# Kernel tuning notes

Hardware: AMD Instinct MI355X
Metric: run time of the kernel (lower is better)

## Reference

```python
"""Hybrid decoder block: parallel Mamba-2 SSD and S5 head groups sharing one input and one output projection, followed by a squared-ReLU MLP, with 16 Hymba-style meta tokens prepended.

Inputs: x (BATCH, SEQ, D_MODEL) float32, meta_tokens (N_META, D_MODEL), per-layer parameters stacked on a leading DEPTH axis, final norm gain (D_MODEL,).
Output: (BATCH, SEQ, D_MODEL).
"""
import math
import jax, jax.numpy as jnp
from jax import lax

D_MODEL = 1024
BATCH = 2
SEQ = 8192
DEPTH = 1

N_META = 16
D_MIX = 2 * D_MODEL
D_SSD = D_MIX // 2
SSD_HEAD_DIM = 64
SSD_HEADS = D_SSD // SSD_HEAD_DIM
SSD_GROUPS = 2
SSD_HEADS_PER_GROUP = SSD_HEADS // SSD_GROUPS
SSD_STATE = 128
SSD_CONV = 4
SSD_CHUNK = 256
D_XBC = D_SSD + 2 * SSD_GROUPS * SSD_STATE
D_S5 = D_MIX - D_SSD
S5_GROUP_WIDTH = 16
S5_GROUPS = D_S5 // S5_GROUP_WIDTH
S5_STATE = 64
D_FF = 4 * D_MODEL
D_IN_PROJ = D_SSD + D_XBC + SSD_HEADS + D_S5
NORM_EPS = 1e-5
DT_MIN = 0.001
DT_MAX = 0.1


def _rmsnorm(x, g):
    xf = x.astype(jnp.float32)
    y = xf * lax.rsqrt(jnp.mean(xf * xf, axis=-1, keepdims=True) + NORM_EPS)
    return (y * g.astype(jnp.float32)).astype(x.dtype)


def _causal_depthwise_conv(x, w, b):
    k, c = w.shape
    y = lax.conv_general_dilated(x, w[:, None, :].astype(x.dtype), window_strides=(1,), padding=[(k - 1, 0)], dimension_numbers=('NWC', 'WIO', 'NWC'), feature_group_count=c)
    return y + b.astype(x.dtype)


def _ssd_mixer(xbc, dt_raw, z, dt_bias, a_log, d_skip, g_norm):
    bsz, length, _ = xbc.shape
    f32 = jnp.float32
    xbc = xbc.astype(f32)
    x_in = xbc[..., :D_SSD]
    b_in = xbc[..., D_SSD:D_SSD + SSD_GROUPS * SSD_STATE]
    c_in = xbc[..., D_SSD + SSD_GROUPS * SSD_STATE:]
    dt = jax.nn.softplus(dt_raw.astype(f32) + dt_bias.astype(f32))
    front = SSD_CHUNK - N_META
    n_real_chunks = -(-(length - N_META) // SSD_CHUNK)
    total = SSD_CHUNK * (1 + n_real_chunks)
    back = total - front - length
    pad = lambda t: jnp.pad(t, ((0, 0), (front, back), (0, 0)))
    n_chunks = total // SSD_CHUNK
    shp = (bsz, n_chunks, SSD_CHUNK, SSD_GROUPS)
    xc = pad(x_in).reshape(shp + (SSD_HEADS_PER_GROUP, SSD_HEAD_DIM))
    bc = pad(b_in).reshape(shp + (SSD_STATE,))
    cc = pad(c_in).reshape(shp + (SSD_STATE,))
    dtc = pad(dt).reshape(shp + (SSD_HEADS_PER_GROUP,))
    a = -jnp.exp(a_log.astype(f32)).reshape(SSD_GROUPS, SSD_HEADS_PER_GROUP)
    a_cs = jnp.cumsum(dtc * a, axis=2)
    xdt = xc * dtc[..., None]
    causal = jnp.tril(jnp.ones((SSD_CHUNK, SSD_CHUNK), dtype=bool))[:, :, None, None]
    seg = a_cs[:, :, :, None] - a_cs[:, :, None, :]
    decay = jnp.exp(jnp.where(causal, seg, -jnp.inf))
    cb = jnp.einsum('bclgn,bcsgn->bclsg', cc, bc)
    y_diag = jnp.einsum('bclsg,bclsgr,bcsgrp->bclgrp', cb, decay, xdt)
    decay_to_end = jnp.exp(a_cs[:, :, -1:] - a_cs)
    chunk_states = jnp.einsum('bclgn,bclgr,bclgrp->bcgrpn', bc, decay_to_end, xdt)
    chunk_decay = jnp.exp(a_cs[:, :, -1])

    def step(state, inp):
        dec, st = inp
        return state * dec[..., None, None] + st, state

    init = jnp.zeros((bsz, SSD_GROUPS, SSD_HEADS_PER_GROUP, SSD_HEAD_DIM, SSD_STATE), f32)
    _, prev = lax.scan(step, init, (jnp.moveaxis(chunk_decay, 1, 0), jnp.moveaxis(chunk_states, 1, 0)))
    prev = jnp.moveaxis(prev, 0, 1)
    y_off = jnp.einsum('bclgn,bcgrpn,bclgr->bclgrp', cc, prev, jnp.exp(a_cs))
    d = d_skip.astype(f32).reshape(SSD_GROUPS, SSD_HEADS_PER_GROUP, 1)
    y = (y_diag + y_off + xc * d).reshape(bsz, total, D_SSD)[:, front:front + length]
    y = y * jax.nn.silu(z.astype(f32))
    return _rmsnorm(y, g_norm)


def _s5_mixer(u, lam_re, lam_im, log_step, b_re, b_im, c_re, c_im, d_skip, w_glu, b_glu, g_norm):
    bsz, length, _ = u.shape
    f32 = jnp.float32
    u = u.astype(f32).reshape(bsz, length, S5_GROUPS, S5_GROUP_WIDTH)
    lr = lam_re.astype(f32)
    li = lam_im.astype(f32)
    step = jnp.exp(log_step.astype(f32))[:, None]
    mag = jnp.exp(lr * step)
    ab_re = mag * jnp.cos(li * step)
    ab_im = mag * jnp.sin(li * step)
    den = lr * lr + li * li
    coef_re = ((ab_re - 1.0) * lr + ab_im * li) / den
    coef_im = (ab_im * lr - (ab_re - 1.0) * li) / den
    br = b_re.astype(f32)
    bi = b_im.astype(f32)
    bb_re = coef_re[..., None] * br - coef_im[..., None] * bi
    bb_im = coef_re[..., None] * bi + coef_im[..., None] * br
    bu_re = jnp.einsum('blgh,gph->blgp', u, bb_re)
    bu_im = jnp.einsum('blgh,gph->blgp', u, bb_im)
    a_re = jnp.broadcast_to(ab_re, (1, length) + ab_re.shape)
    a_im = jnp.broadcast_to(ab_im, (1, length) + ab_im.shape)

    def combine(e_i, e_j):
        ar_i, ai_i, br_i, bi_i = e_i
        ar_j, ai_j, br_j, bi_j = e_j
        return (ar_j * ar_i - ai_j * ai_i,
                ar_j * ai_i + ai_j * ar_i,
                ar_j * br_i - ai_j * bi_i + br_j,
                ar_j * bi_i + ai_j * br_i + bi_j)

    _, _, s_re, s_im = lax.associative_scan(combine, (a_re, a_im, bu_re, bu_im), axis=1)
    y = (jnp.einsum('blgp,ghp->blgh', s_re, c_re.astype(f32))
         - jnp.einsum('blgp,ghp->blgh', s_im, c_im.astype(f32))
         + u * d_skip.astype(f32))
    y = jax.nn.gelu(y.reshape(bsz, length, D_S5), approximate=False)
    v = y @ w_glu.astype(f32) + b_glu.astype(f32)
    y = v[..., :D_S5] * jax.nn.sigmoid(v[..., D_S5:])
    return _rmsnorm(y, g_norm)


def setup_inputs(seed: int = 0) -> dict:
    key = jax.random.key(seed)
    ks = jax.random.split(key, 32)
    f32 = jnp.float32
    nrm = lambda k, s, sc: jax.random.normal(k, s, f32) * sc
    gain = lambda k, s: 1.0 + 0.01 * jax.random.normal(k, s, f32)
    dt = jnp.exp(jax.random.uniform(ks[6], (DEPTH, SSD_HEADS), f32) * (math.log(DT_MAX) - math.log(DT_MIN)) + math.log(DT_MIN))
    dt = jnp.maximum(dt, 1e-4)
    dt_bias = dt + jnp.log(-jnp.expm1(-dt))
    n_idx = jnp.arange(S5_STATE, dtype=f32)
    return {
        'x': nrm(ks[0], (BATCH, SEQ, D_MODEL), 1.0),
        'meta_tokens': nrm(ks[1], (N_META, D_MODEL), 1.0),
        'g_mix': gain(ks[2], (DEPTH, D_MODEL)),
        'w_in': nrm(ks[3], (DEPTH, D_MODEL, D_IN_PROJ), D_MODEL ** -0.5),
        'conv_w': nrm(ks[4], (DEPTH, SSD_CONV, D_XBC), SSD_CONV ** -0.5),
        'conv_b': nrm(ks[5], (DEPTH, D_XBC), 0.01),
        'dt_bias': dt_bias,
        'a_log': jnp.log(jax.random.uniform(ks[7], (DEPTH, SSD_HEADS), f32, 1.0, 16.0)),
        'd_ssd': gain(ks[8], (DEPTH, SSD_HEADS)),
        'g_ssd': gain(ks[9], (DEPTH, D_SSD)),
        'lam_re': -0.5 + nrm(ks[10], (DEPTH, S5_GROUPS, S5_STATE), 0.01),
        'lam_im': math.pi * n_idx + nrm(ks[11], (DEPTH, S5_GROUPS, S5_STATE), 0.01),
        'log_step': jax.random.uniform(ks[12], (DEPTH, S5_GROUPS), f32, math.log(DT_MIN), math.log(DT_MAX)),
        'b_re': nrm(ks[13], (DEPTH, S5_GROUPS, S5_STATE, S5_GROUP_WIDTH), (2 * S5_GROUP_WIDTH) ** -0.5),
        'b_im': nrm(ks[14], (DEPTH, S5_GROUPS, S5_STATE, S5_GROUP_WIDTH), (2 * S5_GROUP_WIDTH) ** -0.5),
        'c_re': nrm(ks[15], (DEPTH, S5_GROUPS, S5_GROUP_WIDTH, S5_STATE), S5_STATE ** -0.5),
        'c_im': nrm(ks[16], (DEPTH, S5_GROUPS, S5_GROUP_WIDTH, S5_STATE), S5_STATE ** -0.5),
        'd_s5': nrm(ks[17], (DEPTH, S5_GROUPS, S5_GROUP_WIDTH), 1.0),
        'w_glu': nrm(ks[18], (DEPTH, D_S5, 2 * D_S5), D_S5 ** -0.5),
        'b_glu': nrm(ks[19], (DEPTH, 2 * D_S5), 0.01),
        'g_s5': gain(ks[20], (DEPTH, D_S5)),
        'w_out': nrm(ks[21], (DEPTH, D_MIX, D_MODEL), D_MIX ** -0.5),
        'g_mlp': gain(ks[22], (DEPTH, D_MODEL)),
        'w_up': nrm(ks[23], (DEPTH, D_MODEL, D_FF), D_MODEL ** -0.5),
        'w_down': nrm(ks[24], (DEPTH, D_FF, D_MODEL), D_FF ** -0.5),
        'g_final': gain(ks[25], (D_MODEL,)),
    }


def reference(x, meta_tokens, g_mix, w_in, conv_w, conv_b, dt_bias, a_log, d_ssd, g_ssd, lam_re, lam_im, log_step, b_re, b_im, c_re, c_im, d_s5, w_glu, b_glu, g_s5, w_out, g_mlp, w_up, w_down, g_final):
    bsz = x.shape[0]
    meta = jnp.broadcast_to(meta_tokens.astype(x.dtype)[None], (bsz, N_META, D_MODEL))
    h = jnp.concatenate([meta, x], axis=1)
    o_xbc = D_SSD
    o_dt = D_SSD + D_XBC
    o_u = o_dt + SSD_HEADS
    for layer in range(DEPTH):
        n = _rmsnorm(h, g_mix[layer])
        proj = n @ w_in[layer]
        z = proj[..., :o_xbc]
        xbc = jax.nn.silu(_causal_depthwise_conv(proj[..., o_xbc:o_dt], conv_w[layer], conv_b[layer]))
        dt_raw = proj[..., o_dt:o_u]
        u = proj[..., o_u:]
        y_ssd = _ssd_mixer(xbc, dt_raw, z, dt_bias[layer], a_log[layer], d_ssd[layer], g_ssd[layer])
        y_s5 = _s5_mixer(u, lam_re[layer], lam_im[layer], log_step[layer], b_re[layer], b_im[layer], c_re[layer], c_im[layer], d_s5[layer], w_glu[layer], b_glu[layer], g_s5[layer])
        mix = jnp.concatenate([y_ssd.astype(h.dtype), y_s5.astype(h.dtype)], axis=-1)
        h = h + mix @ w_out[layer]
        m = _rmsnorm(h, g_mlp[layer]) @ w_up[layer]
        h = h + jnp.square(jax.nn.relu(m)) @ w_down[layer]
    return _rmsnorm(h, g_final)[:, N_META:].astype(x.dtype)
```

## Files before the change

### kernel.hip

```cpp
#include <hip/hip_runtime.h>
#include <cstdio>
#include <cstdint>
namespace pg8 {
#define PG8_LAS __attribute__((address_space(3)))
typedef unsigned short bf16_t;
typedef short bf16x8 __attribute__((ext_vector_type(8)));
typedef float f32x4 __attribute__((ext_vector_type(4)));
typedef unsigned u32x4 __attribute__((ext_vector_type(4)));
constexpr int BM = 256, BK = 64, HALF = 128, HTB = HALF * BK * 2  , STAGE_BYTES = 8 * HTB, NXCD = 8, WGM = 8;

__host__ __device__ __forceinline__ int lds_byte(int r, int c) { const int st = (r >> 4) * 2 + (c >> 5), rr = r & 15, cc = c & 31, ob = rr * 64 + cc * 2; return st * 1024 + (ob ^ (((ob >> 9) & 1) << 5)); }
__host__ __device__ __forceinline__ void stage_rc(int b, int& R, int& C) { const int st = b / 1024, sb = b % 1024, swz = sb ^ (((sb >> 9) & 1) << 5); R = (st >> 1) * 16 + swz / 64; C = (st & 1) * 32 + (swz % 64) / 2; }
__host__ __device__ __forceinline__ int perm32(int rho) { const int n = rho >> 4, i = rho & 15; return 8 * (i >> 2) + 4 * n + (i & 3); }

struct Unit { int pm, pn, g, par, kh; };
struct Gemm { const bf16_t* A; const bf16_t* Bt; int M, N, K, lda, ldb; size_t gsA, gsB; size_t khA = 0, khB = 0; };

struct StaticOrder {
    int nM, nN, nwg, G, c;
    __host__ __device__ void init(int M, int N, int G_, int c_) { nM = M / BM; nN = N / BM; nwg = nM * nN; G = G_; c = c_; }
    __host__ __device__ bool next(int i, Unit& u) const {
        const long L = (long)i * G + c; if (L >= nwg) return false;
        int wgid = (int)L; { const int q = nwg / NXCD, r = nwg % NXCD, xcd = wgid % NXCD, off = wgid / NXCD; wgid = (xcd < r ? xcd * (q + 1) : r * (q + 1) + (xcd - r) * q) + off; }
        const int nig = WGM * nN, gid = wgid / nig, fm = gid * WGM, gsz = (nM - fm) < WGM ? (nM - fm) : WGM;
// ... 367 lines not shown
typedef unsigned short bf16;
typedef unsigned v4u __attribute__((ext_vector_type(4)));
typedef unsigned v2u __attribute__((ext_vector_type(2)));
typedef float f32x4 __attribute__((ext_vector_type(4)));
typedef float f32x2 __attribute__((ext_vector_type(2)));
typedef short bf16x8 __attribute__((ext_vector_type(8)));

constexpr int NT = 512, NWAVES = 8;
constexpr int MR = 16384, MP = 16640;
constexpr int NIN = 3840;
constexpr int NQ = 65;
constexpr float EPS = 1e-5f;
constexpr size_t MiB = 1u << 20;
constexpr size_t WS_SS    = 0;
constexpr size_t WS_DEC   = 256 * 1024;
constexpr size_t WS_A1    = 288 * 1024;
constexpr size_t WS_A16   = 320 * 1024;
constexpr size_t WS_BAR   = 384 * 1024;
constexpr size_t WS_BBAR  = 512 * 1024;
constexpr size_t WS_UMETA = 1 * MiB;
constexpr size_t WS_DTRAW = 1 * MiB + 512 * 1024;
constexpr size_t WS_DT    = 2 * MiB + 640 * 1024;
constexpr size_t WS_ACS   = 254 * MiB + 512 * 1024;
static_assert(WS_DTRAW + 16640 * 16 * 4 <= WS_DT && WS_DT + 65 * 16 * 256 * 4 <= 4 * MiB && WS_ACS + 65 * 16 * 256 * 4 <= 256 * MiB, "smalls");
constexpr size_t WS_WGLU  = 4 * MiB;
constexpr size_t WS_TB5   = 8 * MiB;
constexpr size_t WS_TE5   = 20 * MiB;
constexpr size_t WS_WIN   = 28 * MiB;
constexpr size_t WS_PREV  = 20 * MiB;
constexpr size_t WS_WOUT  = 8 * MiB, WS_WUP = 12 * MiB, WS_WDN = 20 * MiB;
constexpr size_t WS_MIX   = 36 * MiB;
constexpr size_t WS_UA    = 100 * MiB;
constexpr size_t WS_XBCP  = 148 * MiB;
constexpr size_t WS_SEND  = 148 * MiB;
constexpr size_t WS_ST    = 180 * MiB;
constexpr size_t WS_Y5    = 148 * MiB;
constexpr size_t WS_XN    = 197 * MiB;
constexpr size_t WS_XF    = 197 * MiB;
constexpr size_t WS_H1B   = 197 * MiB;
constexpr size_t WS_CT    = 230 * MiB;
constexpr size_t WS_BTK   = WS_CT + 65 * 65536 * 2;
constexpr size_t WS_BF    = WS_BTK + 65 * 65536 * 2;
constexpr size_t WS_HB    = 36 * MiB;
static_assert(WS_BF + 65 * 65536 * 2 <= WS_ACS, "ws");
constexpr int LDS_BYTES = 155648;

__device__ __forceinline__ unsigned f2bf(float f) { unsigned u = __builtin_bit_cast(unsigned, f); return (u + 0x7fffu + ((u >> 16) & 1u)) >> 16; }
__device__ __forceinline__ unsigned pk2(float lo, float hi) { unsigned r; asm("v_cvt_pk_bf16_f32 %0, %1, %2" : "=v"(r) : "v"(lo), "v"(hi)); return r; }
__device__ __forceinline__ float bf2f(unsigned short h) { return __builtin_bit_cast(float, (unsigned)h << 16); }
__device__ __forceinline__ float bflo(unsigned w) { return __builtin_bit_cast(float, w << 16); }
__device__ __forceinline__ float bfhi(unsigned w) { return __builtin_bit_cast(float, w & 0xffff0000u); }
__device__ __forceinline__ float ex2(float x) { return __builtin_amdgcn_exp2f(x); }
__device__ __forceinline__ float expf_(float x) { return __builtin_amdgcn_exp2f(1.44269504f * x); }
__device__ __forceinline__ float wave_sum(float v) {
#pragma unroll
    for (int o = 1; o < 64; o <<= 1) v += __shfl_xor(v, o);
    return v;
}

#define LAS __attribute__((address_space(3)))
#define XB_TMO      128
#define XB_XCNT(j)  (256  + 64 * (j))
#define XB_XSUB(j)  (1280 + 64 * (j))
#define XB_XGEN(j)  (2304 + 64 * (j))
#define XB_TOP      3328
#define XB_TOPGEN   3392
#define XCD_BAR_WORDS 3456
#define XB_SPIN_CAP (1u << 18)

__device__ __forceinline__ unsigned xb_ld(unsigned* p)              { return __hip_atomic_load(p, __ATOMIC_RELAXED, __HIP_MEMORY_SCOPE_AGENT); }
__device__ __forceinline__ unsigned xb_add(unsigned* p, unsigned v) { return __hip_atomic_fetch_add(p, v, __ATOMIC_RELAXED, __HIP_MEMORY_SCOPE_AGENT); }
__device__ __forceinline__ unsigned xb_xcc_id() { return (unsigned)__builtin_amdgcn_s_getreg((3 << 11) | 20) & 0xFu; }
#define XB_SPIN(cond, bar) do { unsigned _sp = 0; while (cond) { __builtin_amdgcn_s_sleep(1); \
    if ((++_sp & 255u) == 0u) { if (xb_ld(&(bar)[XB_TMO])) break; if (_sp > XB_SPIN_CAP) { atomicAdd(&(bar)[XB_TMO], 1u); break; } } } } while (0)

struct XcdBarrier {
    unsigned* bar; unsigned x;
    volatile LAS unsigned* st;
};

__device__ __forceinline__ XcdBarrier xcd_barrier_post(unsigned* bar, volatile LAS unsigned* st) {
    XcdBarrier b; b.bar = bar; b.x = xb_xcc_id(); b.st = st;
    if (threadIdx.x == 0) (void)xb_add(&bar[XB_XCNT(b.x)], 1u);
    return b;
}
__device__ __forceinline__ void xcd_barrier_complete(unsigned* bar, unsigned x, unsigned& nloc, unsigned& nx) {
    const unsigned G = gridDim.x * gridDim.y * gridDim.z;
    unsigned sum, cnt, mine, sp = 0u;
    for (;;) {
        sum = 0u; cnt = 0u; mine = 0u;
#pragma unroll
        for (unsigned j = 0; j < 16; ++j) { const unsigned c = xb_ld(&bar[XB_XCNT(j)]); sum += c; cnt += (c > 0u) ? 1u : 0u; mine = (j == x) ? c : mine; }
        if (sum == G) break;
        __builtin_amdgcn_s_sleep(1);
        if ((++sp & 255u) == 0u) { if (xb_ld(&bar[XB_TMO])) break; if (sp > XB_SPIN_CAP) { atomicAdd(&bar[XB_TMO], 1u); break; } }
    }
    nloc = mine > 0u ? mine : 1u; nx = cnt > 0u ? cnt : 1u;
}

__device__ __forceinline__ void xcd_barrier(const XcdBarrier& b) {
    asm volatile("s_waitcnt vmcnt(0)" ::: "memory");
    __syncthreads();
    if (threadIdx.x == 0) {
        unsigned* bar = b.bar;
        __builtin_amdgcn_s_waitcnt(0);
        unsigned nloc = b.st[0], nx = b.st[1];
        if (nloc == 0u) { xcd_barrier_complete(bar, b.x, nloc, nx); b.st[0] = nloc; b.st[1] = nx; }
        const unsigned old = xb_add(&bar[XB_XSUB(b.x)], 1u);
        const unsigned gen = old / nloc;
        if (old + 1u == (gen + 1u) * nloc) {
            __builtin_amdgcn_fence(__ATOMIC_RELEASE, "agent");
            asm volatile("s_waitcnt vmcnt(0)" ::: "memory");
            const unsigned og = xb_add(&bar[XB_TOP], 1u);
            const unsigned tg = og / nx;
            if (og + 1u == (tg + 1u) * nx) xb_add(&bar[XB_TOPGEN], 1u);
            else XB_SPIN(xb_ld(&bar[XB_TOPGEN]) == tg, bar);
            __builtin_amdgcn_fence(__ATOMIC_ACQUIRE, "agent");
            xb_add(&bar[XB_XGEN(b.x)], 1u);
            asm volatile("s_waitcnt vmcnt(0)" ::: "memory");
        } else {
            XB_SPIN(xb_ld(&bar[XB_XGEN(b.x)]) == gen, bar);
            __builtin_amdgcn_fence(__ATOMIC_ACQUIRE, "agent");
            asm volatile("s_waitcnt vmcnt(0)" ::: "memory");
        }
    }
    __syncthreads();
}

struct Args {
    const float* in[26]; float* out; unsigned char* ws; int ph_lo, ph_hi;
};
enum { I_X = 0, I_META, I_GMIX, I_WIN, I_CONVW, I_CONVB, I_DTB, I_ALOG, I_DSSD, I_GSSD, I_LRE, I_LIM, I_LSTEP, I_BRE, I_BIM, I_CRE, I_CIM, I_DS5, I_WGLU, I_BGLU, I_GS5, I_WOUT, I_GMLP, I_WUP, I_WDN, I_GFIN };

template <int MODE> __device__ __forceinline__ int colmap(int j) {
    if (MODE == 1) { if (j < 2560) return j; if (j < 3584) return j + 16; if (j < 3600) return j - 1024; return -1; }
    if (MODE == 2) { const int pn = j >> 8, r = j & 255; return r < 128 ? pn * 128 + r : 1024 + pn * 128 + (r - 128); }
    return j;
}
template <int MODE> __device__ __forceinline__ void transpose_item(const float* W, int K, int N, bf16* WT, const float* ks0, const float* ks1, float* scr, int item, int nblk, int lane) {
    const int kb = item / nblk, nb = item % nblk, k0 = 64 * kb, n0 = 32 * nb;
    const int src = colmap<MODE>(n0 + (lane & 31));
#pragma unroll
    for (int i = 0; i < 32; ++i) { const int kk = 2 * i + (lane >> 5); const int k = k0 + kk;
        float v = src >= 0 ? W[(size_t)k * N + src] : 0.f;
        if (ks0) v *= (k < 1024 ? ks0[k] : ks1[k - 1024]);
        scr[kk * 33 + (lane & 31)] = v; }
    asm volatile("s_waitcnt lgkmcnt(0)" ::: "memory");
    const int c = lane & 7;
#pragma unroll
    for (int j = 0; j < 4; ++j) { const int n = (lane >> 3) + 8 * j; const float* s = scr + (8 * c) * 33 + n;
        v4u o; o.x = pk2(s[0 * 33], s[1 * 33]); o.y = pk2(s[2 * 33], s[3 * 33]); o.z = pk2(s[4 * 33], s[5 * 33]); o.w = pk2(s[6 * 33], s[7 * 33]);
        *(v4u*)(WT + (size_t)(n0 + n) * K + k0 + 8 * c) = o; }
    asm volatile("s_waitcnt lgkmcnt(0)" ::: "memory");
}

__device__ __forceinline__ void sincos_d(double th, float& sn, float& cs) {
    const double k = rint(th * 0.15915494309189535); const double r = fma(-k, 6.283185307179586, th);
    const double t = r * 0.125, t2 = t * t;
    double s = t * (1.0 + t2 * (-1.0 / 6 + t2 * (1.0 / 120 + t2 * (-1.0 / 5040 + t2 * (1.0 / 362880 + t2 * (-1.0 / 39916800))))));
    double c = 1.0 + t2 * (-0.5 + t2 * (1.0 / 24 + t2 * (-1.0 / 720 + t2 * (1.0 / 40320 + t2 * (-1.0 / 3628800 + t2 * (1.0 / 479001600))))));
#pragma unroll
    for (int i = 0; i < 3; ++i) { const double s2 = 2.0 * s * c, c2 = 1.0 - 2.0 * s * s; s = s2; c = c2; }
    sn = (float)s; cs = (float)c;
}

__device__ __forceinline__ void s5_tables(const Args& a, int g, unsigned char* lds, int tid) {
    f32x2* pw = (f32x2*)lds;
    f32x2* Cc = pw + 17 * 64;
    f32x2* Bb = Cc + 16 * 64;
    float* Kt = (float*)(Bb + 64 * 16);
    unsigned char* ws = a.ws;
    if (tid < 64) {
        const int p = tid; const float lr = a.in[I_LRE][g * 64 + p], li = a.in[I_LIM][g * 64 + p]; const float st = expf(a.in[I_LSTEP][g]);
        float are = 1.f, aim = 0.f;
        for (int tau = 0; tau <= 16; ++tau) {
            const float mag = expf(lr * st * (float)tau); float sn, cs; sincos_d((double)li * (double)st * (double)tau, sn, cs);
            pw[tau * 64 + p] = (f32x2){mag * cs, mag * sn};
            if (tau == 1) { are = mag * cs; aim = mag * sn; ((f32x2*)(ws + WS_A1))[g * 64 + p] = (f32x2){are, aim}; }
            if (tau == 16) ((f32x2*)(ws + WS_A16))[g * 64 + p] = (f32x2){mag * cs, mag * sn};
        }
        const float den = lr * lr + li * li;
        const float cre = ((are - 1.0f) * lr + aim * li) / den, cim = (aim * lr - (are - 1.0f) * li) / den;
        f32x4 brv[4], biv[4];
#pragma unroll
        for (int h4 = 0; h4 < 4; ++h4) { brv[h4] = *(const f32x4*)(a.in[I_BRE] + (g * 64 + p) * 16 + 4 * h4); biv[h4] = *(const f32x4*)(a.in[I_BIM] + (g * 64 + p) * 16 + 4 * h4); }
#pragma unroll
        for (int h = 0; h < 16; ++h) { const float br = brv[h >> 2][h & 3], bi = biv[h >> 2][h & 3];
            const f32x2 v = (f32x2){cre * br - cim * bi, cre * bi + cim * br}; Bb[p * 16 + h] = v; ((f32x2*)(ws + WS_BBAR))[(g * 64 + p) * 16 + h] = v; }
    }
    for (int e = tid; e < 1024; e += NT) Cc[e] = (f32x2){a.in[I_CRE][g * 1024 + e], a.in[I_CIM][g * 1024 + e]};
    __syncthreads();
    {
        const int tau = tid >> 5, h = (tid >> 1) & 15, h0 = (tid & 1) * 8; float acc[8];
#pragma unroll
        for (int j = 0; j < 8; ++j) acc[j] = 0.f;
        for (int p = 0; p < 64; ++p) { const f32x2 c = Cc[h * 64 + p], w = pw[tau * 64 + p]; const float tr = c.x * w.x - c.y * w.y, ti = c.x * w.y + c.y * w.x;
#pragma unroll
            for (int j = 0; j < 8; ++j) { const f32x2 b = Bb[p * 16 + h0 + j]; acc[j] += tr * b.x - ti * b.y; } }
        if (tau == 0) {
#pragma unroll
            for (int j = 0; j < 8; ++j) if (h0 + j == h) acc[j] += a.in[I_DS5][g * 16 + h];
        }
#pragma unroll
        for (int j = 0; j < 8; ++j) Kt[(tau * 16 + h) * 16 + h0 + j] = acc[j];
    }
    __syncthreads();
    bf16* TB = (bf16*)(ws + WS_TB5) + (size_t)g * 256 * 384;
    for (int pc = tid; pc < 256 * 48; pc += NT) {
        const int row = pc / 48, c8 = (pc % 48) * 8, t = row >> 4, h = row & 15; float v[8];
        if (c8 < 256) { const int s = c8 >> 4, h0 = c8 & 15;
#pragma unroll
            for (int j = 0; j < 8; ++j) v[j] = s <= t ? Kt[((t - s) * 16 + h) * 16 + h0 + j] : 0.f;
        } else { const int p0 = (c8 - 256) >> 1;
#pragma unroll
            for (int j = 0; j < 4; ++j) { const f32x2 c = Cc[h * 64 + p0 + j], w = pw[(t + 1) * 64 + p0 + j]; v[2 * j] = c.x * w.x - c.y * w.y; v[2 * j + 1] = -(c.x * w.y + c.y * w.x); }
        }
        v4u o; o.x = pk2(v[0], v[1]); o.y = pk2(v[2], v[3]); o.z = pk2(v[4], v[5]); o.w = pk2(v[6], v[7]);
        *(v4u*)(TB + (size_t)row * 384 + c8) = o;
    }
    bf16* TE = (bf16*)(ws + WS_TE5) + (size_t)g * 256 * 256;
    for (int pc = tid; pc < 256 * 32; pc += NT) {
        const int row = pc >> 5, c8 = (pc & 31) * 8; float v[8];
        if (row < 128) { const int p = row >> 1, ri = row & 1, s = c8 >> 4, h0 = c8 & 15; const f32x2 w = pw[(15 - s) * 64 + p];
#pragma unroll
            for (int j = 0; j < 8; ++j) { const f32x2 b = Bb[p * 16 + h0 + j]; v[j] = ri ? (w.x * b.y + w.y * b.x) : (w.x * b.x - w.y * b.y); }
        } else {
#pragma unroll
            for (int j = 0; j < 8; ++j) v[j] = 0.f;
        }
        v4u o; o.x = pk2(v[0], v[1]); o.y = pk2(v[2], v[3]); o.z = pk2(v[4], v[5]); o.w = pk2(v[6], v[7]);
        *(v4u*)(TE + (size_t)row * 256 + c8) = o;
    }
    __syncthreads();
}

__device__ __forceinline__ void rms_row_to_bf16(const float* xrow, const float* gain, bf16* orow, int lane) {
    unsigned long long* o8 = (unsigned long long*)orow + lane;
    if (!xrow) {
#pragma unroll
        for (int j = 0; j < 4; ++j) o8[64 * j] = 0ull;
        return; }
    const f32x4* xr = (const f32x4*)xrow + lane; const f32x4* gr = (const f32x4*)gain + lane;
    f32x4 v[4]; float s = 0.f;
#pragma unroll
    for (int j = 0; j < 4; ++j) { v[j] = xr[64 * j]; s += (v[j].x * v[j].x + v[j].y * v[j].y) + (v[j].z * v[j].z + v[j].w * v[j].w); }
    const float rstd = 1.f / sqrtf(wave_sum(s) * (1.f / 1024.f) + EPS);
#pragma unroll
    for (int j = 0; j < 4; ++j) { const f32x4 gg = gr[64 * j]; const f32x4 w = v[j] * rstd * gg; o8[64 * j] = (unsigned long long)pk2(w.x, w.y) | ((unsigned long long)pk2(w.z, w.w) << 32); }
}

__device__ __forceinline__ void p0_prologue(const Args& a, unsigned char* lds, int tid, int G) {
    unsigned char* ws = a.ws; const int lane = tid & 63, wave = tid >> 6;
    const int gw = blockIdx.x * NWAVES + wave, NGW = G * NWAVES;
    for (int i = blockIdx.x * NT + tid; i < 4 * 16384; i += G * NT) ((float*)(ws + WS_SS))[i] = 0.f;
    for (int g = (G - 1 - (int)blockIdx.x); g < 64; g += G) s5_tables(a, g, lds, tid);
    __syncthreads();
    float* scr = (float*)(lds + wave * 16384);
    constexpr int NB_IN = NIN / 32, NB_GL = 2048 / 32;
    constexpr int I_IN = 16 * NB_IN, I_GL = 16 * NB_GL;
    const int nT = (G > 128) ? G - 64 : G;
    if ((int)blockIdx.x < nT) for (int it = gw; it < I_IN + I_GL; it += nT * NWAVES) {
        if (it < I_IN) transpose_item<1>(a.in[I_WIN], 1024, 3600, (bf16*)(ws + WS_WIN), nullptr, nullptr, scr, it, NB_IN, lane);
        else transpose_item<2>(a.in[I_WGLU], 1024, 2048, (bf16*)(ws + WS_WGLU), nullptr, nullptr, scr, it - I_IN, NB_GL, lane);
    }
    for (int m = gw; m < MP; m += NGW) {
        const float* src = m < MR ? a.in[I_X] + (size_t)m * 1024 : (m < MR + 16 ? a.in[I_META] + (size_t)(m - MR) * 1024 : nullptr);
        rms_row_to_bf16(src, a.in[I_GMIX], (bf16*)(ws + WS_XN) + (size_t)m * 1024, lane);
    }
}
__device__ __forceinline__ void p6_weights(const Args& a, unsigned char* lds, int tid, int G) {
    unsigned char* ws = a.ws; const int lane = tid & 63, wave = tid >> 6;
    const int gw = blockIdx.x * NWAVES + wave, NGW = G * NWAVES;
    float* scr = (float*)(lds + wave * 16384);
    constexpr int I_O = 32 * 32, I_U = 16 * 128, I_D = 64 * 32;
    for (int it = gw; it < I_O + I_U + I_D; it += NGW) {
        if (it < I_O) transpose_item<0>(a.in[I_WOUT], 2048, 1024, (bf16*)(ws + WS_WOUT), a.in[I_GSSD], a.in[I_GS5], scr, it, 32, lane);
        else if (it < I_O + I_U) transpose_item<0>(a.in[I_WUP], 1024, 4096, (bf16*)(ws + WS_WUP), a.in[I_GMLP], a.in[I_GMLP], scr, it - I_O, 128, lane);
        else transpose_item<0>(a.in[I_WDN], 4096, 1024, (bf16*)(ws + WS_WDN), nullptr, nullptr, scr, it - I_O - I_U, 32, lane);
    }
    __syncthreads();
}

__device__ __forceinline__ int chunk_row(int q, int tok) {
    if (q == 0) return tok < 240 ? -1 : MR + (tok - 240);
    const int b = (q - 1) >> 5, c = (q - 1) & 31;
    if (tok < 0 && c == 0) return MR + 16 + tok;
    return b * 8192 + c * 256 + tok;
}
__device__ __forceinline__ float silu_(float x) { return x * __builtin_amdgcn_rcpf(1.0f + ex2(-1.44269504f * x)); }
__device__ __forceinline__ void p2_conv_unit(const Args& a, int q, int blk, unsigned char* lds, int tid) {
    unsigned char* ws = a.ws;
    bf16* IN = (bf16*)lds;
    bf16* OT = (bf16*)(lds + 40960);
    const bf16* XBCP = (const bf16*)(ws + WS_XBCP);
    const int ch0 = blk * 64;
    for (int pc = tid; pc < 259 * 8; pc += NT) { const int rr = pc >> 3, c8 = (pc & 7) * 8; const int row = chunk_row(q, rr - 3);
        v4u v = (v4u){0u, 0u, 0u, 0u}; if (row >= 0) v = *(const v4u*)(XBCP + (size_t)row * 1536 + ch0 + c8);
        *(v4u*)(IN + rr * 64 + c8) = v; }
    __syncthreads();
    const float* cw = a.in[I_CONVW]; const float* cb = a.in[I_CONVB];
    const bool is_x = blk < 16, is_b = blk >= 16 && blk < 20;
    if (!is_x) {
        bf16* dst = (bf16*)(ws + (is_b ? WS_BTK : WS_CT)) + (size_t)q * 65536 + (is_b ? (blk - 16) : (blk - 20)) * 64;
        for (int pc = tid; pc < 256 * 8; pc += NT) { const int tok = pc >> 3, c8 = (pc & 7) * 8; float o[8];
            const bool zero = (q == 0 && tok < 240);
#pragma unroll
            for (int j = 0; j < 8; ++j) o[j] = cb[ch0 + c8 + j];
#pragma unroll
            for (int k = 0; k < 4; ++k) { const v4u v = *(const v4u*)(IN + (tok + k) * 64 + c8); const unsigned w[4] = {v.x, v.y, v.z, v.w};
#pragma unroll
                for (int j = 0; j < 4; ++j) { o[2 * j] += cw[k * 1536 + ch0 + c8 + 2 * j] * bflo(w[j]); o[2 * j + 1] += cw[k * 1536 + ch0 + c8 + 2 * j + 1] * bfhi(w[j]); } }
#pragma unroll
            for (int j = 0; j < 8; ++j) o[j] = zero ? 0.f : silu_(o[j]);
            v4u ov; ov.x = pk2(o[0], o[1]); ov.y = pk2(o[2], o[3]); ov.z = pk2(o[4], o[5]); ov.w = pk2(o[6], o[7]);
            *(v4u*)(dst + (size_t)tok * 256 + c8) = ov; }
    }
    if (is_x || is_b) {
        for (int it = tid; it < 64 * 32; it += NT) { const int ch = it & 63, t0 = (it >> 6) * 8; float wk[4], in[11], o[8]; const float bias = cb[ch0 + ch];
#pragma unroll
            for (int k = 0; k < 4; ++k) wk[k] = cw[k * 1536 + ch0 + ch];
#pragma unroll
            for (int j = 0; j < 11; ++j) in[j] = bf2f(IN[(t0 + j) * 64 + ch]);
#pragma unroll
            for (int j = 0; j < 8; ++j) { const float v = bias + wk[0] * in[j] + wk[1] * in[j + 1] + wk[2] * in[j + 2] + wk[3] * in[j + 3]; o[j] = (q == 0 && t0 + j < 240) ? 0.f : silu_(v); }
            v4u ov; ov.x = pk2(o[0], o[1]); ov.y = pk2(o[2], o[3]); ov.z = pk2(o[4], o[5]); ov.w = pk2(o[6], o[7]);
            *(v4u*)(OT + ch * 264 + t0) = ov; }
        __syncthreads();
        bf16* dst = is_x ? (bf16*)(ws + WS_XF) + ((size_t)q * 1024 + ch0) * 256 : (bf16*)(ws + WS_BF) + ((size_t)q * 256 + (blk - 16) * 64) * 256;
        for (int pc = tid; pc < 64 * 32; pc += NT) { const int ch = pc >> 5, t8 = (pc & 31) * 8; *(v4u*)(dst + (size_t)ch * 256 + t8) = *(const v4u*)(OT + ch * 264 + t8); }
    }
    __syncthreads();
}
__device__ __forceinline__ void p2_dt_item(const Args& a, int q, int h, int lane) {
    unsigned char* ws = a.ws; const float* DTRAW = (const float*)(ws + WS_DTRAW);
    const float bias = a.in[I_DTB][h], A = -expf(a.in[I_ALOG][h]);
    float dt[4], cs[4]; float run = 0.f;
#pragma unroll
    for (int j = 0; j < 4; ++j) { const int tok = 4 * lane + j; const int row = chunk_row(q, tok);
        float d = 0.f; if (row >= 0) { const float x = DTRAW[(size_t)row * 16 + h] + bias; d = fmaxf(x, 0.f) + __logf(1.0f + expf_(-fabsf(x))); }
        dt[j] = d; run += d * A; cs[j] = run; }
    float incl = run;
#pragma unroll
    for (int o = 1; o < 64; o <<= 1) { const float t = __shfl_up(incl, o); if (lane >= o) incl += t; }
    const float excl = incl - run;
    float* DT = (float*)(ws + WS_DT) + ((size_t)q * 16 + h) * 256 + 4 * lane; float* ACS = (float*)(ws + WS_ACS) + ((size_t)q * 16 + h) * 256 + 4 * lane;
    *(f32x4*)DT = (f32x4){dt[0], dt[1], dt[2], dt[3]}; *(f32x4*)ACS = (f32x4){cs[0] + excl, cs[1] + excl, cs[2] + excl, cs[3] + excl};
    if (lane == 63) ((float*)(ws + WS_DEC))[q * 16 + h] = expf_(cs[3] + excl);
}

#define MFMA16(A, B, C) __builtin_amdgcn_mfma_f32_16x16x32_bf16(A, B, C, 0, 0, 0)
__device__ __forceinline__ void p3_states_unit(const Args& a, int q, int g, int tid) {
    unsigned char* ws = a.ws; const int lane = tid & 63, r = tid >> 6, h = g * 8 + r, fr = lane & 15, fq = lane >> 4;
    const bf16* XF = (const bf16*)(ws + WS_XF) + ((size_t)q * 1024 + h * 64) * 256;
    const bf16* BF = (const bf16*)(ws + WS_BF) + ((size_t)q * 256 + g * 128) * 256;
    const float* DT = (const float*)(ws + WS_DT) + ((size_t)q * 16 + h) * 256; const float* ACS = (const float*)(ws + WS_ACS) + ((size_t)q * 16 + h) * 256;
    const float alast = ACS[255];
    bf16* ST = (bf16*)(ws + WS_ST) + ((size_t)q * 16 + h) * 8192;
#pragma unroll 1
    for (int nh = 0; nh < 2; ++nh) {
        f32x4 acc[4][4];
#pragma unroll
        for (int i = 0; i < 4; ++i)
#pragma unroll
            for (int j = 0; j < 4; ++j) acc[i][j] = (f32x4){0.f, 0.f, 0.f, 0.f};
#pragma unroll 2
        for (int kb = 0; kb < 8; ++kb) {
            const int s0 = kb * 32 + fq * 8;
            float w[8];
            { const f32x4 d0 = *(const f32x4*)(DT + s0), d1 = *(const f32x4*)(DT + s0 + 4), c0 = *(const f32x4*)(ACS + s0), c1 = *(const f32x4*)(ACS + s0 + 4);
#pragma unroll
              for (int j = 0; j < 4; ++j) { w[j] = expf_(alast - c0[j]) * d0[j]; w[4 + j] = expf_(alast - c1[j]) * d1[j]; } }
            bf16x8 Af[4], Bf[4];
#pragma unroll
            for (int i = 0; i < 4; ++i) { const v4u v = *(const v4u*)(XF + (size_t)(i * 16 + fr) * 256 + s0);
                v4u o; o.x = pk2(bflo(v.x) * w[0], bfhi(v.x) * w[1]); o.y = pk2(bflo(v.y) * w[2], bfhi(v.y) * w[3]); o.z = pk2(bflo(v.z) * w[4], bfhi(v.z) * w[5]); o.w = pk2(bflo(v.w) * w[6], bfhi(v.w) * w[7]);
                Af[i] = __builtin_bit_cast(bf16x8, o); }
#pragma unroll
            for (int j = 0; j < 4; ++j) Bf[j] = *(const bf16x8*)(BF + (size_t)((nh * 4 + j) * 16 + fr) * 256 + s0);
#pragma unroll
            for (int i = 0; i < 4; ++i)
#pragma unroll
                for (int j = 0; j < 4; ++j) acc[i][j] = MFMA16(Bf[j], Af[i], acc[i][j]);
        }
#pragma unroll
        for (int i = 0; i < 4; ++i)
#pragma unroll
            for (int j = 0; j < 4; ++j) { v2u o; o.x = pk2(acc[i][j][0], acc[i][j][1]); o.y = pk2(acc[i][j][2], acc[i][j][3]);
                *(v2u*)(ST + (i * 16 + fr) * 128 + (nh * 4 + j) * 16 + fq * 4) = o; }
    }
}

__device__ __forceinline__ void p4_ssd_scan_item(const Args& a, int item, int tid) {
    unsigned char* ws = a.ws; const int e = item * 2048 + tid * 4;
    const int b = e >> 17, hpn = e & 131071, h = hpn >> 13;
    const bf16* ST = (const bf16*)(ws + WS_ST); bf16* PREV = (bf16*)(ws + WS_PREV); const float* DEC = (const float*)(ws + WS_DEC);
    v2u st[32]; float dec[32];
    st[0] = *(const v2u*)(ST + hpn); dec[0] = 0.f;
#pragma unroll
    for (int k = 1; k < 32; ++k) { const int q = b * 32 + k; st[k] = *(const v2u*)(ST + (size_t)q * 131072 + hpn); dec[k] = DEC[q * 16 + h]; }
    float s0 = bflo(st[0].x), s1 = bfhi(st[0].x), s2 = bflo(st[0].y), s3 = bfhi(st[0].y);
#pragma unroll
    for (int c = 0; c < 32; ++c) {
        v2u o; o.x = pk2(s0, s1); o.y = pk2(s2, s3); *(v2u*)(PREV + (size_t)(b * 32 + c) * 131072 + hpn) = o;
        if (c < 31) { const float d = dec[c + 1]; const v2u v = st[c + 1];
            s0 = s0 * d + bflo(v.x); s1 = s1 * d + bfhi(v.x); s2 = s2 * d + bflo(v.y); s3 = s3 * d + bfhi(v.y); }
    }
}
__device__ __forceinline__ void p4_s5_scan_item(const Args& a, int item, unsigned char* lds, int tid) {
    unsigned char* ws = a.ws; const int b = item >> 7, g = (item >> 1) & 63, p = (item & 1) * 32 + (tid & 31), seg = tid >> 5;
    const f32x2 a1 = ((const f32x2*)(ws + WS_A1))[g * 64 + p], a16 = ((const f32x2*)(ws + WS_A16))[g * 64 + p];
    const f32x2* Bb = (const f32x2*)(ws + WS_BBAR) + (size_t)(g * 64 + p) * 16;
    const bf16* UM = (const bf16*)(ws + WS_UMETA);
    const f32x2* SE = (const f32x2*)(ws + WS_SEND) + ((size_t)(g * 1024 + b * 512 + seg * 32) * 64 + p);
    f32x2 se[32];
#pragma unroll
    for (int j = 0; j < 32; ++j) se[j] = SE[(size_t)j * 64];
    float sr = 0.f, si = 0.f;
    f32x2 bbv[16];
#pragma unroll
    for (int h = 0; h < 16; ++h) bbv[h] = Bb[h];
    for (int s = 0; s < 16; ++s) { float br = 0.f, bi = 0.f;
        const v4u u0 = *(const v4u*)(UM + s * 1024 + g * 16), u1 = *(const v4u*)(UM + s * 1024 + g * 16 + 8); const unsigned uw[8] = {u0.x, u0.y, u0.z, u0.w, u1.x, u1.y, u1.z, u1.w};
#pragma unroll
        for (int h = 0; h < 16; ++h) { const float u = (h & 1) ? bfhi(uw[h >> 1]) : bflo(uw[h >> 1]); const f32x2 bb = bbv[h]; br += bb.x * u; bi += bb.y * u; }
        const float nr = a1.x * sr - a1.y * si + br, ni = a1.x * si + a1.y * sr + bi; sr = nr; si = ni; }
    float er = 0.f, ei = 0.f;
#pragma unroll
    for (int j = 0; j < 32; ++j) { const float nr = a16.x * er - a16.y * ei + se[j].x, ni = a16.x * ei + a16.y * er + se[j].y; er = nr; ei = ni; }
    f32x2* EL = (f32x2*)lds;
    EL[seg * 32 + (tid & 31)] = (f32x2){er, ei};
    float pr = a16.x, pi = a16.y;
#pragma unroll
    for (int k = 0; k < 5; ++k) { const float nr = pr * pr - pi * pi, ni = 2.f * pr * pi; pr = nr; pi = ni; }
    __syncthreads();
    for (int k = 0; k < seg; ++k) { const f32x2 ek = EL[k * 32 + (tid & 31)]; const float nr = pr * sr - pi * si + ek.x, ni = pr * si + pi * sr + ek.y; sr = nr; si = ni; }
    unsigned* UA = (unsigned*)((bf16*)(ws + WS_UA) + ((size_t)(g * 1024 + b * 512 + seg * 32) * 384 + 256 + 2 * p));
#pragma unroll
    for (int j = 0; j < 32; ++j) { UA[(size_t)j * 192] = pk2(sr, si);
        const float nr = a16.x * sr - a16.y * si + se[j].x, ni = a16.x * si + a16.y * sr + se[j].y; sr = nr; si = ni; }
    __syncthreads();
}

__device__ __forceinline__ void p5_ssd_out_unit(const Args& a, int q, int g, int half, unsigned char* lds, int tid) {
    unsigned char* ws = a.ws; const int lane = tid & 63, r = tid >> 6, h = g * 8 + r, fr = lane & 15, fq = lane >> 4;
    bf16* CBs = (bf16*)lds;
    float* ACSs = (float*)(lds + 256 * 264 * 2);
    float* DTs = ACSs + 8 * 256;
    const bf16* CT = (const bf16*)(ws + WS_CT) + (size_t)q * 65536 + g * 128;
    const bf16* BTK = (const bf16*)(ws + WS_BTK) + (size_t)q * 65536 + g * 128;
    for (int i = tid; i < 2048; i += NT) { ACSs[i] = ((const float*)(ws + WS_ACS))[((size_t)q * 16 + g * 8) * 256 + i]; DTs[i] = ((const float*)(ws + WS_DT))[((size_t)q * 16 + g * 8) * 256 + i]; }
    {
        int cnt = 0;
#pragma unroll 1
        for (int ti = 0; ti < 8; ++ti) {
            const int lt = half ? 4 + ti : (ti < 4 ? ti : 8 + ti);
#pragma unroll 1
            for (int stl = 0; stl <= lt; ++stl, ++cnt) {
                if ((cnt & 7) != r) continue;
                f32x4 c = (f32x4){0.f, 0.f, 0.f, 0.f};
#pragma unroll
                for (int k = 0; k < 4; ++k) { const bf16x8 Af = *(const bf16x8*)(CT + (size_t)(lt * 16 + fr) * 256 + k * 32 + fq * 8);
                    const bf16x8 Bf = *(const bf16x8*)(BTK + (size_t)(stl * 16 + fr) * 256 + k * 32 + fq * 8); c = MFMA16(Af, Bf, c); }
#pragma unroll
                for (int e = 0; e < 4; ++e) CBs[(lt * 16 + fq * 4 + e) * 264 + stl * 16 + fr] = (bf16)f2bf(c[e]);
            }
        }
    }
    __syncthreads();
    const bf16* XF = (const bf16*)(ws + WS_XF) + ((size_t)q * 1024 + h * 64) * 256;
    const bf16* PREV = (const bf16*)(ws + WS_PREV) + ((size_t)(q - 1) * 16 + h) * 8192;
    const float* acs = ACSs + r * 256; const float* dts = DTs + r * 256;
    const float dsk = a.in[I_DSSD][h];
    const int b = (q - 1) >> 5, c = (q - 1) & 31; const int m0 = b * 8192 + c * 256;
    bf16* MIX = (bf16*)(ws + WS_MIX); float* SSS = (float*)(ws + WS_SS);
#pragma unroll 1
    for (int lbi = 0; lbi < 2; ++lbi) {
        const int lb = half ? 1 + lbi : 3 * lbi;
        f32x4 acc[4][4];
#pragma unroll
        for (int i = 0; i < 4; ++i)
#pragma unroll
            for (int j = 0; j < 4; ++j) acc[i][j] = (f32x4){0.f, 0.f, 0.f, 0.f};
#pragma unroll 1
        for (int k = 0; k < 4; ++k) { bf16x8 Af[4], Bf[4];
#pragma unroll
            for (int i = 0; i < 4; ++i) Af[i] = *(const bf16x8*)(CT + (size_t)(lb * 64 + i * 16 + fr) * 256 + k * 32 + fq * 8);
#pragma unroll
            for (int j = 0; j < 4; ++j) Bf[j] = *(const bf16x8*)(PREV + (size_t)(j * 16 + fr) * 128 + k * 32 + fq * 8);
#pragma unroll
            for (int i = 0; i < 4; ++i)
#pragma unroll
                for (int j = 0; j < 4; ++j) acc[i][j] = MFMA16(Bf[j], Af[i], acc[i][j]); }
#pragma unroll
        for (int i = 0; i < 4; ++i) { const float sc = expf_(acs[lb * 64 + i * 16 + fr]);
#pragma unroll
            for (int j = 0; j < 4; ++j) acc[i][j] *= sc; }
        const int nsb = 2 * lb + 2;
#pragma unroll 1
        for (int sb = 0; sb < nsb; ++sb) {
            const int s0 = sb * 32 + fq * 8;
            bf16x8 Bf[4];
#pragma unroll
            for (int j = 0; j < 4; ++j) Bf[j] = *(const bf16x8*)(XF + (size_t)(j * 16 + fr) * 256 + s0);
            float as[8], ds[8];
#pragma unroll
            for (int j = 0; j < 8; ++j) { as[j] = acs[s0 + j]; ds[j] = dts[s0 + j]; }
#pragma unroll
            for (int i = 0; i < 4; ++i) {
                const int l = lb * 64 + i * 16 + fr;
                if (sb * 32 > lb * 64 + i * 16 + 15) continue;
                const float al = acs[l];
                const v4u v = *(const v4u*)(CBs + l * 264 + s0); const unsigned w4[4] = {v.x, v.y, v.z, v.w}; float pv[8];
#pragma unroll
                for (int j = 0; j < 4; ++j) {
                    const float p0 = bflo(w4[j]) * expf_(fminf(al - as[2 * j], 0.f)) * ds[2 * j], p1 = bfhi(w4[j]) * expf_(fminf(al - as[2 * j + 1], 0.f)) * ds[2 * j + 1];
                    const int sa = s0 + 2 * j, sbq = sa + 1;
                    pv[2 * j] = (sa < l) ? p0 : (sa == l ? p0 + dsk : 0.f); pv[2 * j + 1] = (sbq < l) ? p1 : (sbq == l ? p1 + dsk : 0.f); }
                v4u o; o.x = pk2(pv[0], pv[1]); o.y = pk2(pv[2], pv[3]); o.z = pk2(pv[4], pv[5]); o.w = pk2(pv[6], pv[7]);
                const bf16x8 Af = __builtin_bit_cast(bf16x8, o);
#pragma unroll
                for (int j = 0; j < 4; ++j) acc[i][j] = MFMA16(Bf[j], Af, acc[i][j]);
            }
        }
#pragma unroll
        for (int i = 0; i < 4; ++i) {
            const int l = lb * 64 + i * 16 + fr; float ssq = 0.f;
            bf16* zrow = MIX + (size_t)(m0 + l) * 2048 + h * 64 + fq * 4;
#pragma unroll
            for (int j = 0; j < 4; ++j) {
                const v2u zv = *(const v2u*)(zrow + j * 16);
                const float y0 = acc[i][j][0] * silu_(bflo(zv.x)), y1 = acc[i][j][1] * silu_(bfhi(zv.x)), y2 = acc[i][j][2] * silu_(bflo(zv.y)), y3 = acc[i][j][3] * silu_(bfhi(zv.y));
                v2u o; o.x = pk2(y0, y1); o.y = pk2(y2, y3); *(v2u*)(zrow + j * 16) = o;
                ssq += (y0 * y0 + y1 * y1) + (y2 * y2 + y3 * y3);
            }
            ssq += __shfl_xor(ssq, 16); ssq += __shfl_xor(ssq, 32);
            if (fq == 0) atomicAdd(SSS + m0 + l, ssq);
        }
    }
    __syncthreads();
}

__device__ __forceinline__ void p10_final(const Args& a, int tid, int G) {
    const int lane = tid & 63, wave = tid >> 6; const int gw = blockIdx.x * NWAVES + wave, NGW = G * NWAVES;
    const float* SSF = (const float*)(a.ws + WS_SS) + 3 * 16384; const f32x4* gf = (const f32x4*)a.in[I_GFIN] + lane;
    for (int m = gw; m < MR; m += NGW) { f32x4* row = (f32x4*)(a.out + (size_t)m * 1024) + lane; const float rs = 1.0f / sqrtf(SSF[m] * (1.0f / 1024.0f) + EPS);
#pragma unroll
        for (int j = 0; j < 4; ++j) row[64 * j] = row[64 * j] * rs * gf[64 * j]; }
}

__global__ void __launch_bounds__(NT, 2) fwd_kernel(Args args) {
    extern __shared__ __attribute__((aligned(16))) unsigned char lds[];
    cg::grid_group grid = cg::this_grid();
    const int tid = threadIdx.x, G = gridDim.x, bx = blockIdx.x;
    unsigned char* ws = args.ws;
    PG8_LAS unsigned char* ldsl = (PG8_LAS unsigned char*)lds;
    const int lo = args.ph_lo, hi = args.ph_hi;
#ifndef SKIPMASK
#define SKIPMASK 0
#endif
#define IN(k) (!((SKIPMASK >> (k)) & 1) && lo <= (k) && (k) < hi)
    volatile LAS unsigned* bst = (volatile LAS unsigned*)(ldsl + 155136);
    if (tid < 2) bst[tid] = 0u;
    __syncthreads();
    XcdBarrier xbar = xcd_barrier_post((unsigned*)(ws + WS_BAR), bst);
#define SEAM(k) do { if (IN(k) && IN((k) + 1)) { if ((k) == 0) grid.sync(); else xcd_barrier(xbar); } } while (0)
    float* SS = (float*)(ws + WS_SS);
    if (IN(0)) { const int tid = pg8::fresh_tid(); p0_prologue(args, lds, tid, G); }
    SEAM(0);
    if (IN(1)) {
        pg8::Gemm g{(const bf16*)(ws + WS_XN), (const bf16*)(ws + WS_WIN), MP, NIN, 1024, 1024, 1024, 0, 0}; pg8::StaticOrder S; S.init(MP, NIN, G, bx);
        pg8::EpiInProj E{(bf16*)(ws + WS_MIX), (bf16*)(ws + WS_XBCP), (bf16*)(ws + WS_UA), (bf16*)(ws + WS_UMETA), (float*)(ws + WS_DTRAW)};
        pg8::gemm_phase<pg8::EpiInProj, pg8::StaticOrder, true, true>(ldsl, g, S, E);
    }
    SEAM(1);
    if (IN(2)) {
        const int tid = pg8::fresh_tid(), wave = tid >> 6, lane = tid & 63;
        for (int u = bx; u < NQ * 24; u += G) p2_conv_unit(args, u / 24, u % 24, lds, tid);
        for (int it = bx * NWAVES + wave; it < NQ * 16; it += G * NWAVES) p2_dt_item(args, it >> 4, it & 15, lane);
    }
    SEAM(2);
    const int nS3 = (G / 2 < 126) ? G / 2 : 126;
    if (IN(3)) {
        const int tid = pg8::fresh_tid();
        if (bx < nS3) { for (int u = bx; u < 126; u += nS3) { const int qi = u >> 1; p3_states_unit(args, qi < 32 ? qi : qi + 1, u & 1, tid); } }
        pg8::Gemm g{(const bf16*)(ws + WS_UA), (const bf16*)(ws + WS_TE5), 1024, 256, 256, 384, 256, (size_t)1024 * 384 * 2, (size_t)256 * 256 * 2};
        pg8::BatchOrder S; S.init(256, 4, G, nS3, bx);
        pg8::EpiS5a E{(float*)(ws + WS_SEND)};
        pg8::gemm_phase<pg8::EpiS5a, pg8::BatchOrder, true, true>(ldsl, g, S, E);
    }
    SEAM(3);
    if (IN(4)) {
        const int tid = pg8::fresh_tid();
        for (int it = bx; it < 384; it += G) { if (it < 256) p4_s5_scan_item(args, it, lds, tid); else p4_ssd_scan_item(args, it - 256, tid); }
    }
    SEAM(4);
    if (IN(5)) {
        const int tid = pg8::fresh_tid();
#ifndef NO_SSDOUT
        for (int u = bx; u < 256; u += G) p5_ssd_out_unit(args, 1 + (u >> 2), (u >> 1) & 1, u & 1, lds, tid);
        __syncthreads();
#endif
        pg8::Gemm g{(const bf16*)(ws + WS_UA), (const bf16*)(ws + WS_TB5), 1024, 256, 384, 384, 384, (size_t)1024 * 384 * 2, (size_t)256 * 384 * 2};
        pg8::BatchOrder S; S.init(256, 4, G, 0, bx);
        pg8::EpiS5b E{(bf16*)(ws + WS_Y5)};
        pg8::gemm_phase<pg8::EpiS5b, pg8::BatchOrder, true, true>(ldsl, g, S, E);
    }
    SEAM(5);
    if (IN(6)) {
        const int tid = pg8::fresh_tid();
        p6_weights(args, lds, tid, G);
        pg8::Gemm g{(const bf16*)(ws + WS_Y5), (const bf16*)(ws + WS_WGLU), MR, 2048, 1024, 1024, 1024, 0, 0}; pg8::StaticOrder S; S.init(MR, 2048, G, bx);
        pg8::EpiGlu E{(bf16*)(ws + WS_MIX), args.in[I_BGLU], SS + 16384};
        pg8::gemm_phase<pg8::EpiGlu, pg8::StaticOrder, true, true>(ldsl, g, S, E);
    }
    SEAM(6);
    if (IN(7)) {
        pg8::Gemm g{(const bf16*)(ws + WS_MIX), (const bf16*)(ws + WS_WOUT), MR, 1024, 1024, 2048, 2048, 0, 0, (size_t)1024 * 2, (size_t)1024 * 2};
        pg8::SplitKOrder S; S.base.init(MR, 1024, G, bx);
        pg8::EpiOut E{args.in[I_X], args.out, (bf16*)(ws + WS_H1B), SS, SS + 16384, SS + 2 * 16384};
        pg8::gemm_phase<pg8::EpiOut, pg8::SplitKOrder, true, true>(ldsl, g, S, E);
    }
    SEAM(7);
    if (IN(8)) {
        pg8::Gemm g{(const bf16*)(ws + WS_H1B), (const bf16*)(ws + WS_WUP), MR, 4096, 1024, 1024, 1024, 0, 0}; pg8::StaticOrder S; S.init(MR, 4096, G, bx);
        pg8::EpiUp E{(bf16*)(ws + WS_HB), SS + 2 * 16384};
        pg8::gemm_phase<pg8::EpiUp, pg8::StaticOrder, true, true>(ldsl, g, S, E);
    }
    SEAM(8);
    const int fused_fin = (G == 256 && lo <= 9 && hi >= 11) ? 1 : 0;
    if (IN(9)) {
        pg8::Gemm g{(const bf16*)(ws + WS_HB), (const bf16*)(ws + WS_WDN), MR, 1024, 4096, 4096, 4096, 0, 0}; pg8::StaticOrder S; S.init(MR, 1024, G, bx);
        pg8::EpiDown E{args.out, SS + 3 * 16384, (unsigned*)(ws + WS_BAR) + 3584, args.in[I_GFIN], fused_fin};
        pg8::gemm_phase<pg8::EpiDown, pg8::StaticOrder, true, true>(ldsl, g, S, E);
    }
    if (!fused_fin) {
        SEAM(9);
        if (IN(10)) { const int tid = pg8::fresh_tid(); p10_final(args, tid, G); }
    }
#undef IN
#undef SEAM
}

#ifndef N_LAUNCHES
#define N_LAUNCHES 1
#endif
extern "C" void kernel_launch(void* const* d_in, const int* in_sizes, int n_in, void* d_out, int out_size, void* d_ws, size_t ws_size, hipStream_t stream) {
    static int grid = 0;
    if (grid == 0) {
        int dev = 0, cus = 0, per_cu = 0;
        hipGetDevice(&dev); hipDeviceGetAttribute(&cus, hipDeviceAttributeMultiprocessorCount, dev);
        hipFuncSetAttribute((const void*)fwd_kernel, hipFuncAttributeMaxDynamicSharedMemorySize, LDS_BYTES);
        hipOccupancyMaxActiveBlocksPerMultiprocessor(&per_cu, (const void*)fwd_kernel, NT, LDS_BYTES);
        if (per_cu < 1) { fprintf(stderr, "occupancy query says %d blocks per CU\n", per_cu); per_cu = 1; }
        grid = cus * 1;
        (void)hipGetLastError();
    }
    hipMemsetAsync((char*)d_ws + WS_BAR, 0, 16384, stream);
    Args a{};
    for (int i = 0; i < 26; ++i) a.in[i] = (const float*)d_in[i];
    a.out = (float*)d_out; a.ws = (unsigned char*)d_ws;
    if (N_LAUNCHES == 1) {
        a.ph_lo = 0; a.ph_hi = 11;
        void* args[] = {&a};
        hipError_t e = hipLaunchCooperativeKernel((const void*)fwd_kernel, dim3(grid), dim3(NT), args, LDS_BYTES, stream);
        if (e != hipSuccess) fprintf(stderr, "cooperative launch failed: %s (grid %d)\n", hipGetErrorString(e), grid);
    } else {
        for (int p = 0; p < 11; ++p) { a.ph_lo = p; a.ph_hi = p + 1; hipLaunchKernelGGL(fwd_kernel, dim3(grid), dim3(NT), LDS_BYTES, stream, a); }
    }
}
```

Before: 872.1 us.

## Split SSD state units finer, hoist conv weights, and factor off-diagonal decay

Result: no change. 866.2 us (-0.7%).

```diff
diff --git a/kernel.hip b/kernel.hip
--- a/kernel.hip
+++ b/kernel.hip
@@ -693,23 +693,29 @@
     const bool is_x = blk < 16, is_b = blk >= 16 && blk < 20;
     if (!is_x) {
         bf16* dst = (bf16*)(ws + (is_b ? WS_BTK : WS_CT)) + (size_t)q * 65536 + (is_b ? (blk - 16) : (blk - 20)) * 64;
-        for (int pc = tid; pc < 256 * 8; pc += NT) { const int tok = pc >> 3, c8 = (pc & 7) * 8; float o[8];
+        const int c8 = (tid & 7) * 8; float wreg[4][8], breg[8];
+#pragma unroll
+        for (int j = 0; j < 8; ++j) { breg[j] = cb[ch0 + c8 + j];
+#pragma unroll
+            for (int k = 0; k < 4; ++k) wreg[k][j] = cw[k * 1536 + ch0 + c8 + j]; }
+        for (int pc = tid; pc < 256 * 8; pc += NT) { const int tok = pc >> 3; float o[8];
             const bool zero = (q == 0 && tok < 240);
 #pragma unroll
-            for (int j = 0; j < 8; ++j) o[j] = cb[ch0 + c8 + j];
+            for (int j = 0; j < 8; ++j) o[j] = breg[j];
 #pragma unroll
             for (int k = 0; k < 4; ++k) { const v4u v = *(const v4u*)(IN + (tok + k) * 64 + c8); const unsigned w[4] = {v.x, v.y, v.z, v.w};
 #pragma unroll
-                for (int j = 0; j < 4; ++j) { o[2 * j] += cw[k * 1536 + ch0 + c8 + 2 * j] * bflo(w[j]); o[2 * j + 1] += cw[k * 1536 + ch0 + c8 + 2 * j + 1] * bfhi(w[j]); } }
+                for (int j = 0; j < 4; ++j) { o[2 * j] += wreg[k][2 * j] * bflo(w[j]); o[2 * j + 1] += wreg[k][2 * j + 1] * bfhi(w[j]); } }
 #pragma unroll
             for (int j = 0; j < 8; ++j) o[j] = zero ? 0.f : silu_(o[j]);
             v4u ov; ov.x = pk2(o[0], o[1]); ov.y = pk2(o[2], o[3]); ov.z = pk2(o[4], o[5]); ov.w = pk2(o[6], o[7]);
             *(v4u*)(dst + (size_t)tok * 256 + c8) = ov; }
     }
     if (is_x || is_b) {
-        for (int it = tid; it < 64 * 32; it += NT) { const int ch = it & 63, t0 = (it >> 6) * 8; float wk[4], in[11], o[8]; const float bias = cb[ch0 + ch];
-#pragma unroll
-            for (int k = 0; k < 4; ++k) wk[k] = cw[k * 1536 + ch0 + ch];
+        const int ch = tid & 63; float wk[4]; const float bias = cb[ch0 + ch];
+#pragma unroll
+        for (int k = 0; k < 4; ++k) wk[k] = cw[k * 1536 + ch0 + ch];
+        for (int it = tid; it < 64 * 32; it += NT) { const int t0 = (it >> 6) * 8; float in[11], o[8];
 #pragma unroll
             for (int j = 0; j < 11; ++j) in[j] = bf2f(IN[(t0 + j) * 64 + ch]);
 #pragma unroll
@@ -740,15 +746,14 @@
 }
 
 #define MFMA16(A, B, C) __builtin_amdgcn_mfma_f32_16x16x32_bf16(A, B, C, 0, 0, 0)
-__device__ __forceinline__ void p3_states_unit(const Args& a, int q, int g, int tid) {
+__device__ __forceinline__ void p3_states_unit(const Args& a, int q, int g, int nh, int tid) {
     unsigned char* ws = a.ws; const int lane = tid & 63, r = tid >> 6, h = g * 8 + r, fr = lane & 15, fq = lane >> 4;
     const bf16* XF = (const bf16*)(ws + WS_XF) + ((size_t)q * 1024 + h * 64) * 256;
     const bf16* BF = (const bf16*)(ws + WS_BF) + ((size_t)q * 256 + g * 128) * 256;
     const float* DT = (const float*)(ws + WS_DT) + ((size_t)q * 16 + h) * 256; const float* ACS = (const float*)(ws + WS_ACS) + ((size_t)q * 16 + h) * 256;
     const float alast = ACS[255];
     bf16* ST = (bf16*)(ws + WS_ST) + ((size_t)q * 16 + h) * 8192;
-#pragma unroll 1
-    for (int nh = 0; nh < 2; ++nh) {
+    {
         f32x4 acc[4][4];
 #pragma unroll
         for (int i = 0; i < 4; ++i)
@@ -872,7 +877,7 @@
         for (int i = 0; i < 4; ++i)
 #pragma unroll
             for (int j = 0; j < 4; ++j) acc[i][j] = (f32x4){0.f, 0.f, 0.f, 0.f};
-#pragma unroll 1
+#pragma unroll 2
         for (int k = 0; k < 4; ++k) { bf16x8 Af[4], Bf[4];
 #pragma unroll
             for (int i = 0; i < 4; ++i) Af[i] = *(const bf16x8*)(CT + (size_t)(lb * 64 + i * 16 + fr) * 256 + k * 32 + fq * 8);
@@ -896,12 +901,20 @@
             float as[8], ds[8];
 #pragma unroll
             for (int j = 0; j < 8; ++j) { as[j] = acs[s0 + j]; ds[j] = dts[s0 + j]; }
+            float fs[8];
+#pragma unroll
+            for (int j = 0; j < 8; ++j) fs[j] = expf_(as[7] - as[j]) * ds[j];
 #pragma unroll
             for (int i = 0; i < 4; ++i) {
                 const int l = lb * 64 + i * 16 + fr;
                 if (sb * 32 > lb * 64 + i * 16 + 15) continue;
                 const float al = acs[l];
                 const v4u v = *(const v4u*)(CBs + l * 264 + s0); const unsigned w4[4] = {v.x, v.y, v.z, v.w}; float pv[8];
+                if (sb * 32 + 31 < lb * 64 + i * 16) {
+                    const float gl = expf_(al - as[7]);
+#pragma unroll
+                    for (int j = 0; j < 4; ++j) { pv[2 * j] = bflo(w4[j]) * (gl * fs[2 * j]); pv[2 * j + 1] = bfhi(w4[j]) * (gl * fs[2 * j + 1]); }
+                } else
 #pragma unroll
                 for (int j = 0; j < 4; ++j) {
                     const float p0 = bflo(w4[j]) * expf_(fminf(al - as[2 * j], 0.f)) * ds[2 * j], p1 = bfhi(w4[j]) * expf_(fminf(al - as[2 * j + 1], 0.f)) * ds[2 * j + 1];
@@ -973,9 +986,9 @@
     const int nS3 = (G / 2 < 126) ? G / 2 : 126;
     if (IN(3)) {
         const int tid = pg8::fresh_tid();
-        if (bx < nS3) { for (int u = bx; u < 126; u += nS3) { const int qi = u >> 1; p3_states_unit(args, qi < 32 ? qi : qi + 1, u & 1, tid); } }
+        for (int u = bx; u < 252; u += G) { const int qi = u >> 2; p3_states_unit(args, qi < 32 ? qi : qi + 1, (u >> 1) & 1, u & 1, tid); }
         pg8::Gemm g{(const bf16*)(ws + WS_UA), (const bf16*)(ws + WS_TE5), 1024, 256, 256, 384, 256, (size_t)1024 * 384 * 2, (size_t)256 * 256 * 2};
-        pg8::BatchOrder S; S.init(256, 4, G, nS3, bx);
+        pg8::BatchOrder S; S.init(256, 4, G, 0, bx);
         pg8::EpiS5a E{(float*)(ws + WS_SEND)};
         pg8::gemm_phase<pg8::EpiS5a, pg8::BatchOrder, true, true>(ldsl, g, S, E);
     }
```
